# Performance work log

Hardware: AMD Instinct MI355X
Metric: run time of the kernel (lower is better)

## Reference

```python
"""Hybrid bidirectional encoder block: parallel MLA + windowed-GQA mixers with Griffin-style gated merge,
squared-ReLU MLP, adaLN conditioning, T5 relative bias (shared), final RMSNorm.

Inputs:
  x         (BATCH, SEQ, D_MODEL) float32  residual stream
  c         (BATCH, D_MODEL)      float32  per-sequence conditioning vector
  positions (BATCH, SEQ)          int32    absolute token positions (offset + arange)
  per-layer weights stacked on a leading DEPTH axis; rel_bias and norm_final shared.
Output:
  (BATCH, SEQ, D_MODEL)
"""
import math
import jax, jax.numpy as jnp
from jax import lax
import numpy as np

D_MODEL = 1024
BATCH = 8
SEQ = 4096
DEPTH = 1

MLA_HEADS = 8
MLA_NOPE = 128
MLA_ROPE = 64
MLA_V = 128
Q_LORA = 384
KV_LORA = 256
ROPE_THETA = 10000.0
SWA_HEADS = 8
SWA_KV_HEADS = 2
SWA_HEAD_DIM = 128
WINDOW = 128
BLOCK = 128
N_BUCKETS = 32
MAX_DISTANCE = 128
D_FF = 4 * D_MODEL
N_BRANCHES = 2
N_MOD = 6
EPS = 1e-6
NEG_INF = -1e30

SPLITS = (Q_LORA, KV_LORA, MLA_ROPE,
          SWA_HEADS * SWA_HEAD_DIM, SWA_KV_HEADS * SWA_HEAD_DIM, SWA_KV_HEADS * SWA_HEAD_DIM,
          N_BRANCHES * D_MODEL)
D_IN = sum(SPLITS)


def rmsnorm(x, g):
    xf = x.astype(jnp.float32)
    y = xf * lax.rsqrt(jnp.mean(xf * xf, axis=-1, keepdims=True) + EPS) * g.astype(jnp.float32)
    return y.astype(x.dtype)


def rope_angles(pos, dim):
    inv = ROPE_THETA ** (-jnp.arange(0, dim, 2, dtype=jnp.float32) / dim)
    ang = pos.astype(jnp.float32)[..., None] * inv
    return jnp.cos(ang), jnp.sin(ang)


def apply_rope(x, cos, sin):
    half = x.shape[-1] // 2
    x1 = x[..., :half].astype(jnp.float32)
    x2 = x[..., half:].astype(jnp.float32)
    out = jnp.concatenate([x1 * cos - x2 * sin, x2 * cos + x1 * sin], axis=-1)
    return out.astype(x.dtype)


def t5_bucket(rel):
    half = N_BUCKETS // 2
    max_exact = half // 2
    ret = jnp.where(rel > 0, half, 0)
    n = jnp.abs(rel)
    nf = jnp.maximum(n, 1).astype(jnp.float32)
    large = max_exact + (jnp.log(nf / max_exact) / math.log(MAX_DISTANCE / max_exact)
                         * (half - max_exact)).astype(jnp.int32)
    large = jnp.minimum(large, half - 1)
    return ret + jnp.where(n < max_exact, n, large)


def mla_branch(cq, ckv, kr, pos, q_norm, w_uq, kv_norm, w_ukv):
    B, S, _ = cq.shape
    nb = S // BLOCK
    q = (rmsnorm(cq, q_norm) @ w_uq).reshape(B, S, MLA_HEADS, MLA_NOPE + MLA_ROPE)
    q_nope, q_rope = q[..., :MLA_NOPE], q[..., MLA_NOPE:]
    kv = (rmsnorm(ckv, kv_norm) @ w_ukv).reshape(B, S, MLA_HEADS, MLA_NOPE + MLA_V)
    k_nope, v = kv[..., :MLA_NOPE], kv[..., MLA_NOPE:]
    cos, sin = rope_angles(pos, MLA_ROPE)
    q_rope = apply_rope(q_rope, cos[:, :, None], sin[:, :, None])
    k_rope = apply_rope(kr, cos, sin)
    scale = (MLA_NOPE + MLA_ROPE) ** -0.5
    qn_b = q_nope.reshape(B, nb, BLOCK, MLA_HEADS, MLA_NOPE).transpose(1, 0, 2, 3, 4)
    qr_b = q_rope.reshape(B, nb, BLOCK, MLA_HEADS, MLA_ROPE).transpose(1, 0, 2, 3, 4)

    def attend(args):
        qn, qr = args
        s = (jnp.einsum('bqhd,bkhd->bhqk', qn, k_nope)
             + jnp.einsum('bqhr,bkr->bhqk', qr, k_rope))
        p = jax.nn.softmax(s.astype(jnp.float32) * scale, axis=-1).astype(v.dtype)
        return jnp.einsum('bhqk,bkhd->bqhd', p, v)

    o = lax.map(attend, (qn_b, qr_b))
    return o.transpose(1, 0, 2, 3, 4).reshape(B, S, MLA_HEADS * MLA_V)


def swa_branch(q, k, v, pos, rel_bias, sink):
    B, S, _ = q.shape
    nb = S // BLOCK
    G = SWA_HEADS // SWA_KV_HEADS
    span = BLOCK + 2 * WINDOW
    q = q.reshape(B, S, SWA_KV_HEADS, G, SWA_HEAD_DIM) * (SWA_HEAD_DIM ** -0.5)
    k = k.reshape(B, S, SWA_KV_HEADS, SWA_HEAD_DIM)
    v = v.reshape(B, S, SWA_KV_HEADS, SWA_HEAD_DIM)
    pad = ((0, 0), (WINDOW, WINDOW), (0, 0), (0, 0))
    kp = jnp.pad(k, pad)
    vp = jnp.pad(v, pad)
    posp = jnp.pad(pos, ((0, 0), (WINDOW, WINDOW)))
    validp = jnp.pad(jnp.ones((S,), dtype=bool), (WINDOW, WINDOW))
    q_b = q.reshape(B, nb, BLOCK, SWA_KV_HEADS, G, SWA_HEAD_DIM).transpose(1, 0, 2, 3, 4, 5)
    pq_b = pos.reshape(B, nb, BLOCK).transpose(1, 0, 2)
    starts = jnp.arange(nb, dtype=jnp.int32) * BLOCK
    bias_tab = rel_bias.astype(jnp.float32)
    sink_f = sink.astype(jnp.float32).reshape(1, SWA_KV_HEADS, G, 1, 1)

    def attend(args):
        qb, pqb, start = args
        kb = lax.dynamic_slice_in_dim(kp, start, span, axis=1)
        vb = lax.dynamic_slice_in_dim(vp, start, span, axis=1)
        pk = lax.dynamic_slice_in_dim(posp, start, span, axis=1)
        ok = lax.dynamic_slice_in_dim(validp, start, span, axis=0)
        rel = pk[:, None, :] - pqb[:, :, None]
        mask = ok[None, None, :] & (jnp.abs(rel) <= WINDOW)
        bias = bias_tab[t5_bucket(rel)]
        bias = bias.transpose(0, 3, 1, 2).reshape(B, SWA_KV_HEADS, G, BLOCK, span)
        s = jnp.einsum('bqngd,bknd->bngqk', qb, kb).astype(jnp.float32) + bias
        s = jnp.where(mask[:, None, None], s, NEG_INF)
        sk = jnp.broadcast_to(sink_f, (B, SWA_KV_HEADS, G, BLOCK, 1))
        p = jax.nn.softmax(jnp.concatenate([s, sk], axis=-1), axis=-1)[..., :-1]
        return jnp.einsum('bngqk,bknd->bqngd', p.astype(vb.dtype), vb)

    o = lax.map(attend, (q_b, pq_b, starts))
    return o.transpose(1, 0, 2, 3, 4, 5).reshape(B, S, SWA_HEADS * SWA_HEAD_DIM)


def setup_inputs(seed: int = 0) -> dict:
    key = jax.random.key(seed)
    ks = jax.random.split(key, 24)
    D = D_MODEL
    f32 = jnp.float32

    def w(k, shape, fan_in, gain=1.0):
        return jax.random.normal(k, shape, f32) * (gain * fan_in ** -0.5)

    def gain(k, shape):
        return 1.0 + 0.01 * jax.random.normal(k, shape, f32)

    x = jax.random.normal(ks[0], (BATCH, SEQ, D), f32)
    c = jax.random.normal(ks[1], (BATCH, D), f32)
    offset = jax.random.randint(ks[2], (BATCH, 1), 0, 1024, dtype=jnp.int32)
    positions = offset + jnp.arange(SEQ, dtype=jnp.int32)[None, :]
    return {
        "x": x,
        "c": c,
        "positions": positions,
        "w_ada": w(ks[3], (DEPTH, D, N_MOD * D), D, 0.1),
        "b_ada": 0.01 * jax.random.normal(ks[4], (DEPTH, N_MOD * D), f32),
        "norm_mix": gain(ks[5], (DEPTH, D)),
        "w_in": w(ks[6], (DEPTH, D, D_IN), D),
        "q_norm": gain(ks[7], (DEPTH, Q_LORA)),
        "w_uq": w(ks[8], (DEPTH, Q_LORA, MLA_HEADS * (MLA_NOPE + MLA_ROPE)), Q_LORA),
        "kv_norm": gain(ks[9], (DEPTH, KV_LORA)),
        "w_ukv": w(ks[10], (DEPTH, KV_LORA, MLA_HEADS * (MLA_NOPE + MLA_V)), KV_LORA),
        "rel_bias": 0.5 * jax.random.normal(ks[11], (N_BUCKETS, SWA_HEADS), f32),
        "sink": 0.5 * jax.random.normal(ks[12], (DEPTH, SWA_HEADS), f32),
        "w_o_mla": w(ks[13], (DEPTH, MLA_HEADS * MLA_V, D), MLA_HEADS * MLA_V),
        "w_o_swa": w(ks[14], (DEPTH, SWA_HEADS * SWA_HEAD_DIM, D), SWA_HEADS * SWA_HEAD_DIM),
        "w_out": w(ks[15], (DEPTH, D, D), D),
        "norm_mlp": gain(ks[16], (DEPTH, D)),
        "w_ff1": w(ks[17], (DEPTH, D, D_FF), D),
        "w_ff2": w(ks[18], (DEPTH, D_FF, D), D_FF),
        "norm_final": gain(ks[19], (D,)),
    }


def reference(x, c, positions, w_ada, b_ada, norm_mix, w_in, q_norm, w_uq, kv_norm, w_ukv,
              rel_bias, sink, w_o_mla, w_o_swa, w_out, norm_mlp, w_ff1, w_ff2, norm_final):
    B, S, D = x.shape
    split_idx = [int(i) for i in np.cumsum(SPLITS)[:-1]]
    c_act = jax.nn.silu(c)
    for l in range(DEPTH):
        mod = c_act @ w_ada[l] + b_ada[l]
        sh1, sc1, g1, sh2, sc2, g2 = jnp.split(mod, N_MOD, axis=-1)

        h = rmsnorm(x, norm_mix[l]) * (1.0 + sc1[:, None, :]) + sh1[:, None, :]
        proj = h @ w_in[l]
        cq, ckv, kr, qs, ks_, vs, gates = jnp.split(proj, split_idx, axis=-1)
        y_a = mla_branch(cq, ckv, kr, positions, q_norm[l], w_uq[l], kv_norm[l], w_ukv[l]) @ w_o_mla[l]
        y_b = swa_branch(qs, ks_, vs, positions, rel_bias, sink[l]) @ w_o_swa[l]
        gates = jax.nn.sigmoid(gates.astype(jnp.float32)).astype(x.dtype).reshape(B, S, N_BRANCHES, D)
        merged = gates[:, :, 0] * y_a + gates[:, :, 1] * y_b
        x = x + g1[:, None, :] * (merged @ w_out[l])

        h = rmsnorm(x, norm_mlp[l]) * (1.0 + sc2[:, None, :]) + sh2[:, None, :]
        ff = jnp.square(jax.nn.relu(h @ w_ff1[l])) @ w_ff2[l]
        x = x + g2[:, None, :] * ff
    return rmsnorm(x, norm_final)
```

## Files before the change

### kernel.hip

```cpp
#include <hip/hip_runtime.h>
#include <hip/hip_bf16.h>
#include <cstdio>
#include <cstdint>

#ifndef DBG_MIX_SCALE
#define DBG_MIX_SCALE 1.0f
#endif
#ifndef MK_N_LAUNCHES
#define MK_N_LAUNCHES 1
#endif

constexpr int BATCH = 8, SEQ = 4096, DM = 1024, M = BATCH * SEQ;
constexpr int QL = 384, KVL = 256, LATP = 640;
constexpr int MH = 8, NOPE = 128, ROPE = 64, QKD = NOPE + ROPE, VD = 128;
constexpr int SH = 8, SKVH = 2, SHD = 128;
constexpr int DFF = 4096, DIN = 4288, DINP = 4352, NMOD = 6 * DM;
constexpr float EPS = 1e-6f, LOG2E = 1.4426950408889634f;
constexpr float C2_MLA = 0.07216878364870323f * LOG2E;
constexpr float C2_SWA = 0.08838834764831845f * LOG2E;

namespace pg8 {
#define PG8_LAS __attribute__((address_space(3)))
typedef unsigned short bf16_t;
typedef short bf16x8 __attribute__((ext_vector_type(8)));
typedef float f32x4 __attribute__((ext_vector_type(4)));
typedef float f32x2 __attribute__((ext_vector_type(2)));
typedef unsigned u32x4 __attribute__((ext_vector_type(4)));
constexpr int BM = 256, BK = 64, HALF = 128, HTB = HALF * BK * 2, STAGE_BYTES = 8 * HTB, NXCD = 8, WGM = 8;

__host__ __device__ __forceinline__ int lds_byte(int r, int c) { const int st = (r >> 4) * 2 + (c >> 5), rr = r & 15, cc = c & 31, ob = rr * 64 + cc * 2; return st * 1024 + (ob ^ (((ob >> 9) & 1) << 5)); }
__host__ __device__ __forceinline__ void stage_rc(int b, int& R, int& C) { const int st = b / 1024, sb = b % 1024, swz = sb ^ (((sb >> 9) & 1) << 5); R = (st >> 1) * 16 + swz / 64; C = (st & 1) * 32 + (swz % 64) / 2; }
__host__ __device__ __forceinline__ int perm32(int rho) { const int n = rho >> 4, i = rho & 15; return 8 * (i >> 2) + 4 * n + (i & 3); }

struct Unit { int pm, pn; };
struct Gemm { const bf16_t* A; const bf16_t* Bt; int lda, K; };

struct StaticOrder {
    int nM, nN, nwg, G, c;
    __host__ __device__ void init(int M_, int N_, int G_, int c_) { nM = M_ / BM; nN = N_ / BM; nwg = nM * nN; G = G_; c = c_; }
    __host__ __device__ bool next(int i, Unit& u) const {
        const long L = (long)i * G + c; if (L >= nwg) return false;
        int wgid = (int)L; { const int q = nwg / NXCD, r = nwg % NXCD, xcd = wgid % NXCD, off = wgid / NXCD; wgid = (xcd < r ? xcd * (q + 1) : r * (q + 1) + (xcd - r) * q) + off; }
        const int nig = WGM * nN, gid = wgid / nig, fm = gid * WGM, gsz = (nM - fm) < WGM ? (nM - fm) : WGM;
        u.pm = fm + ((wgid % nig) % gsz); u.pn = (wgid % nig) / gsz; return true;
    }
};
struct PairOrder {
    StaticOrder so;
    __host__ __device__ bool next(int i, Unit& u) const { Unit t; if (!so.next(i >> 1, t)) return false; const int s = i & 1; u.pm = t.pm + s * so.nM; u.pn = t.pn + s * so.nN; return true; }
};

__device__ __forceinline__ unsigned cvt_pk_bf16(float lo, float hi) { unsigned r; asm volatile("v_cvt_pk_bf16_f32 %0, %1, %2" : "=v"(r) : "v"(lo), "v"(hi)); return r; }
__device__ __forceinline__ u32x4 pack8(const f32x4 a, const f32x4 b) { u32x4 w; w.x = cvt_pk_bf16(a[0], a[1]); w.y = cvt_pk_bf16(a[2], a[3]); w.z = cvt_pk_bf16(b[0], b[1]); w.w = cvt_pk_bf16(b[2], b[3]); return w; }
__device__ __forceinline__ void unpack8(const u32x4 w, f32x4& a, f32x4& b) {
    a[0] = __uint_as_float(w.x << 16); a[1] = __uint_as_float(w.x & 0xffff0000u); a[2] = __uint_as_float(w.y << 16); a[3] = __uint_as_float(w.y & 0xffff0000u);
    b[0] = __uint_as_float(w.z << 16); b[1] = __uint_as_float(w.z & 0xffff0000u); b[2] = __uint_as_float(w.w << 16); b[3] = __uint_as_float(w.w & 0xffff0000u); }

typedef f32x4 Acc[2][2][4][2];
typedef unsigned u32x2 __attribute__((ext_vector_type(2)));
__device__ __forceinline__ unsigned pack4_u8(const f32x4 g) {
    const unsigned a = (unsigned)__builtin_rintf(g[0] * 255.f), b = (unsigned)__builtin_rintf(g[1] * 255.f), c = (unsigned)__builtin_rintf(g[2] * 255.f), d = (unsigned)__builtin_rintf(g[3] * 255.f);
    return a | (b << 8) | (c << 16) | (d << 24); }
__device__ __forceinline__ f32x4 unpack4_u8(unsigned w) {
    f32x4 r; r[0] = (float)(w & 255u); r[1] = (float)((w >> 8) & 255u); r[2] = (float)((w >> 16) & 255u); r[3] = (float)(w >> 24); return r * (1.f / 255.f); }

struct EpiProj {
    bf16_t *LAT, *KR, *QS, *KS, *VS; unsigned char* GT; float *ssq_q, *ssq_kv; const float* cs;
    __device__ __forceinline__ void operator()(const Acc& acc, const Unit& u, int wr, int wc, int fr, int fq) const {
        const int pn = u.pn, row0 = u.pm * BM + wr * 64 + fr, cl = wc * 32 + 8 * fq;
        if (pn <= 2) {
#pragma unroll
            for (int bj = 0; bj < 2; ++bj) {
// ... 29 lines not shown
                for (int m = 0; m < 4; ++m) { bf16_t* rowp = base + (size_t)(row0 + ai * HALF + m * 16) * ldc + colt + cl;
#pragma unroll
                    for (int bj = 0; bj < 2; ++bj) *(u32x4*)(rowp + bj * HALF) = pack8(acc[ai][bj][m][0] * sc, acc[ai][bj][m][1] * sc); }
        } else {
            const int colt = (pn - 9) * 256;
#pragma unroll
            for (int ai = 0; ai < 2; ++ai)
#pragma unroll
                for (int m = 0; m < 4; ++m) { unsigned char* rowp = GT + (size_t)(row0 + ai * HALF + m * 16) * 2048 + colt + cl;
#pragma unroll
                    for (int bj = 0; bj < 2; ++bj) { f32x4 v[2];
#pragma unroll
                        for (int n = 0; n < 2; ++n)
#pragma unroll
                            for (int j = 0; j < 4; ++j) v[n][j] = __builtin_amdgcn_rcpf(1.f + __builtin_amdgcn_exp2f(-LOG2E * acc[ai][bj][m][n][j]));
                        *(u32x2*)(rowp + bj * HALF) = (u32x2){pack4_u8(v[0]), pack4_u8(v[1])}; } }
        }
    }
};
struct EpiQ {
    bf16_t* Qm; const float* ssq_q; const float* cs;
    __device__ __forceinline__ void operator()(const Acc& acc, const Unit& u, int wr, int wc, int fr, int fq) const {
        const int row0 = u.pm * BM + wr * 64 + fr;
#pragma unroll
        for (int bj = 0; bj < 2; ++bj) {
            const int gc = u.pn * 256 + bj * 128 + wc * 32, j0 = gc % QKD; const bool rope = j0 >= NOPE; const int p0 = (j0 - NOPE) + 8 * fq;
#pragma unroll
            for (int ai = 0; ai < 2; ++ai)
#pragma unroll
                for (int m = 0; m < 4; ++m) { const int row = row0 + ai * HALF + m * 16;
                    const float rs = __builtin_amdgcn_rsqf(ssq_q[row] * (1.f / QL) + EPS) * C2_MLA;
                    f32x4 v0 = acc[ai][bj][m][0] * rs, v1 = acc[ai][bj][m][1] * rs;
                    if (rope) { const f32x4 c0 = *(const f32x4*)(cs + (size_t)row * 64 + p0), c1 = *(const f32x4*)(cs + (size_t)row * 64 + p0 + 4); f32x4 o0, o1;
                        o0[0] = v0[0] * c0[0] - v0[1] * c0[1]; o0[1] = v0[1] * c0[0] + v0[0] * c0[1]; o0[2] = v0[2] * c0[2] - v0[3] * c0[3]; o0[3] = v0[3] * c0[2] + v0[2] * c0[3];
                        o1[0] = v1[0] * c1[0] - v1[1] * c1[1]; o1[1] = v1[1] * c1[0] + v1[0] * c1[1]; o1[2] = v1[2] * c1[2] - v1[3] * c1[3]; o1[3] = v1[3] * c1[2] + v1[2] * c1[3];
                        v0 = o0; v1 = o1; }
                    *(u32x4*)(Qm + (size_t)row * (MH * QKD) + gc + 8 * fq) = pack8(v0, v1);
                    asm volatile("" ::: "memory"); }
        }
    }
};
struct EpiKV {
    bf16_t* KN; bf16_t* VM; const float* ssq_kv;
    __device__ __forceinline__ void operator()(const Acc& acc, const Unit& u, int wr, int wc, int fr, int fq) const {
        const int row0 = u.pm * BM + wr * 64 + fr, col0 = u.pn * HALF + wc * 32 + 8 * fq;
#pragma unroll
        for (int ai = 0; ai < 2; ++ai)
#pragma unroll
            for (int m = 0; m < 4; ++m) { const int row = row0 + ai * HALF + m * 16; const float rs = __builtin_amdgcn_rsqf(ssq_kv[row] * (1.f / KVL) + EPS);
#pragma unroll
                for (int bj = 0; bj < 2; ++bj) *(u32x4*)((bj ? VM : KN) + (size_t)row * DM + col0) = pack8(acc[ai][bj][m][0] * rs, acc[ai][bj][m][1] * rs); }
    }
};
struct EpiMerge {
    const unsigned char* GT; bf16_t* T; bf16_t* MG; int s;
    __device__ __forceinline__ void operator()(const Acc& acc, const Unit& u, int wr, int wc, int fr, int fq) const {
        const int pm = u.pm, pn = u.pn;
        const int row0 = pm * BM + wr * 64 + fr, col0 = pn * BM + wc * 32 + 8 * fq;
#pragma unroll
        for (int ai = 0; ai < 2; ++ai)
#pragma unroll
            for (int m = 0; m < 4; ++m) { const int row = row0 + ai * HALF + m * 16;
#pragma unroll
                for (int bj = 0; bj < 2; ++bj) { const int col = col0 + bj * HALF; const u32x2 gw = *(const u32x2*)(GT + (size_t)row * 2048 + s * DM + col); const f32x4 g0 = unpack4_u8(gw.x), g1 = unpack4_u8(gw.y);
                    f32x4 v0 = acc[ai][bj][m][0] * g0, v1 = acc[ai][bj][m][1] * g1;
                    if (s == 0) *(u32x4*)(T + (size_t)row * DM + col) = pack8(v0, v1);
                    else { f32x4 t0, t1; unpack8(*(const u32x4*)(T + (size_t)row * DM + col), t0, t1); *(u32x4*)(MG + (size_t)row * DM + col) = pack8((v0 + t0) * DBG_MIX_SCALE, (v1 + t1) * DBG_MIX_SCALE); } } }
    }
};
struct EpiResid {
    const float* base; float* out; const float* gmod;
    __device__ __forceinline__ void operator()(const Acc& acc, const Unit& u, int wr, int wc, int fr, int fq) const {
        const int row0 = u.pm * BM + wr * 64 + fr, col0 = u.pn * BM + wc * 32 + 8 * fq; const float* gb = gmod + (size_t)((u.pm * BM) / SEQ) * NMOD;
        f32x4 gv[2][2];
#pragma unroll
        for (int bj = 0; bj < 2; ++bj)
#pragma unroll
            for (int n = 0; n < 2; ++n) gv[bj][n] = *(const f32x4*)(gb + col0 + bj * HALF + 4 * n);
#pragma unroll
        for (int ai = 0; ai < 2; ++ai)
#pragma unroll
            for (int m = 0; m < 4; ++m) { const size_t off = (size_t)(row0 + ai * HALF + m * 16) * DM + col0;
#pragma unroll
                for (int bj = 0; bj < 2; ++bj)
#pragma unroll
                    for (int n = 0; n < 2; ++n) { const f32x4 b = *(const f32x4*)(base + off + bj * HALF + 4 * n); *(f32x4*)(out + off + bj * HALF + 4 * n) = b + gv[bj][n] * acc[ai][bj][m][n]; }
                if (m & 1) asm volatile("" ::: "memory"); }
    }
};
struct EpiRelu2 {
    bf16_t* U;
    __device__ __forceinline__ void operator()(const Acc& acc, const Unit& u, int wr, int wc, int fr, int fq) const {
        const int row0 = u.pm * BM + wr * 64 + fr, col0 = u.pn * BM + wc * 32 + 8 * fq;
#pragma unroll
        for (int ai = 0; ai < 2; ++ai)
#pragma unroll
            for (int m = 0; m < 4; ++m) { bf16_t* rowp = U + (size_t)(row0 + ai * HALF + m * 16) * DFF + col0;
#pragma unroll
                for (int bj = 0; bj < 2; ++bj) { f32x4 v[2];
#pragma unroll
                    for (int n = 0; n < 2; ++n)
#pragma unroll
                        for (int j = 0; j < 4; ++j) { const float r = fmaxf(acc[ai][bj][m][n][j], 0.f); v[n][j] = r * r; }
                    *(u32x4*)(rowp + bj * HALF) = pack8(v[0], v[1]); } }
    }
};

template <class Epi, class Sched, bool ALIGN_EPI>
__device__ __forceinline__ void gemm_phase(PG8_LAS unsigned char* lds, const Gemm g, const Sched& S, const Epi& E) {
    int tid_ = threadIdx.x; asm volatile("" : "+v"(tid_));
    const int tid = tid_, wid = __builtin_amdgcn_readfirstlane(tid >> 6), lane = tid & 63, wr = wid >> 2, wc = wid & 3, fr = lane & 15, fq = lane >> 4;
    const int K = g.K, nt = K / BK;
    unsigned voffA[2], voffB[2];
#pragma unroll
    for (int i = 0; i < 2; ++i) { int R, C; stage_rc(tid * 16 + i * 8192, R, C); const int Rb = (R & ~31) + perm32(R & 31);
        voffA[i] = (unsigned)(R * g.lda + C) * 2u; voffB[i] = (unsigned)(Rb * K + C) * 2u; }
    const size_t kstep = (size_t)(BK * 2);
    const size_t hA = (size_t)HALF * g.lda * 2, hB = (size_t)HALF * K * 2, tA = 2 * hA, tB = 2 * hB;
    const unsigned ldsw = (unsigned)wid * 1024u;
    const int aoff = lds_byte(wr * 64 + fr, fq * 8), boff = lds_byte(wc * 32 + fr, fq * 8);
#define PG8_SA(b, h) (((b) * 2 + (h)) * HTB)
#define PG8_SB(b, h) ((4 + (b) * 2 + (h)) * HTB)
#define PG8_STAGE(bufoff, gbase, voff) do { _Pragma("unroll") for (int _i = 0; _i < 2; ++_i) \
        __builtin_amdgcn_global_load_lds((const unsigned*)((const char*)(gbase) + (voff)[_i]), (PG8_LAS unsigned*)(lds + (bufoff) + ldsw + _i * 8192), 16, 0, 0); } while (0)
#define PG8_LDA(dst, b, h) do { _Pragma("unroll") for (int m = 0; m < 4; ++m) _Pragma("unroll") for (int k = 0; k < 2; ++k) dst[m][k] = *(const PG8_LAS bf16x8*)(lds + PG8_SA(b, h) + aoff + m * 2048 + k * 1024); } while (0)
#define PG8_LDB(dst, b, h) do { _Pragma("unroll") for (int n = 0; n < 2; ++n) _Pragma("unroll") for (int k = 0; k < 2; ++k) dst[n][k] = *(const PG8_LAS bf16x8*)(lds + PG8_SB(b, h) + boff + n * 2048 + k * 1024); } while (0)
// ... 218 lines not shown
  finishSM(pA0, pA1, alA, l_reg, pa0, pa1, pa2, pa3); SBAR();
  pv_d0(o, vb0, pa0, pa1, pa2, pa3); partialSM<MODE == 1>(pB0, pB1, m_reg, mnB, alB, kp_l + (NT - 1) * KVBLK, qpos, bt_l, hi);
  __syncthreads(); RESC(alB);
  finishSM(pB0, pB1, alB, l_reg, pa0, pa1, pa2, pa3); SBAR();
  pv_d0(o, vb0 + SHM_V, pa0, pa1, pa2, pa3);
  if (hi == 0) li_l[r32] = l_reg; asm volatile("s_waitcnt lgkmcnt(0)" ::: "memory");
  float rli[16];
#pragma unroll
  for (int r = 0; r < 16; ++r) rli[r] = __builtin_amdgcn_rcpf(li_l[crow(r, hi)]);
#pragma unroll
  for (int r = 0; r < 16; ++r) { const int orow = crow(r, hi);
#pragma unroll
    for (int d0 = 0; d0 < 4; ++d0) { const float v = o[d0][r] * rli[r]; const unsigned u = __float_as_uint(v); Ow[(long)orow * ldo + d0 * 32 + r32] = (bf16)((u + 0x7fffu + ((u >> 16) & 1u)) >> 16); } }
#undef SLOAD
#undef SWRITE
#undef SWAIT
#undef RESC
}
#undef SBAR
}

constexpr int NWAVES = 8;
constexpr int N_LAUNCHES = MK_N_LAUNCHES;
constexpr int PER_PHASE = 12;
static_assert(N_LAUNCHES == 1 || N_LAUNCHES == PER_PHASE, "MK_N_LAUNCHES is 1 or 12");

constexpr size_t MiB = 1u << 20;
constexpr size_t WS_CTL = 0, CTL_ZERO_BYTES = 1 * MiB;
constexpr size_t CTL_SSQQ = 64 * 1024, CTL_SSQKV = 192 * 1024, CTL_MOD = 320 * 1024;
constexpr size_t WS_BT = 1 * MiB, WS_CS = 2 * MiB;
constexpr size_t WS_SMALL = 1 * MiB + 64 * 1024;
constexpr size_t WS_WIN = 10 * MiB, WS_WUQ = 19 * MiB, WS_WUKV = 21 * MiB, WS_WO2 = 22 * MiB, WS_WOUT = 26 * MiB, WS_W1 = 28 * MiB, WS_W2 = 36 * MiB;
constexpr size_t WS_XN = 44 * MiB;
constexpr size_t WS_KN = 44 * MiB;
constexpr size_t WS_QS = 108 * MiB;
constexpr size_t WS_KS = 172 * MiB, WS_VS = 188 * MiB, WS_KR = 204 * MiB;
constexpr size_t WS_GT = 208 * MiB;
constexpr size_t WS_LAT = 272 * MiB;
constexpr size_t WS_OA = 272 * MiB;
constexpr size_t WS_QM = 336 * MiB, WS_VM = 432 * MiB;
constexpr size_t WS_T = 336 * MiB, WS_MG = 400 * MiB;
constexpr size_t WS_X1 = 44 * MiB;
constexpr size_t WS_H2 = 172 * MiB;
constexpr size_t WS_U = 236 * MiB;
constexpr size_t WS_END = 496 * MiB;
constexpr int CW_BAR = 4096;

constexpr int RING_OFF = 0, RING_BYTES = 131072;
constexpr int LDSCTL_OFF = RING_BYTES, MISC_OFF = LDSCTL_OFF + 320;
constexpr int LDS_BYTES = 147456;
static_assert(att::L_END <= RING_BYTES, "attention LDS");

// ... 104 lines not shown
        f32x4 g = ((const GAS f32x4*)gain)[lane + 64 * j]; f32x4 y = v[j] * rstd * g;
        if (msc) { const f32x4 a = ((const GAS f32x4*)msc)[lane + 64 * j], b = ((const GAS f32x4*)msh)[lane + 64 * j]; y = y * (a + 1.f) + b; }
        if constexpr (TO_BF16) ((GAS unsigned long long*)orow)[lane + 64 * j] = (unsigned long long)pk2(y.x, y.y) | ((unsigned long long)pk2(y.z, y.w) << 32);
        else ((GAS f32x4*)orow)[lane + 64 * j] = y;
    }
}

struct Args { const float* in[20]; float* out; unsigned char* ws; int ph_lo, ph_hi, li, pad; };

__global__ void __launch_bounds__(NWAVES * 64, 2) fwd(Args args) {
    extern __shared__ __attribute__((aligned(16))) unsigned char lds[];
    LAS unsigned char* const L = (LAS unsigned char*)lds;
    volatile LAS unsigned* const MISC = (volatile LAS unsigned*)(L + MISC_OFF);
    const int tid = threadIdx.x, lane = tid & 63, wave = __builtin_amdgcn_readfirstlane(tid >> 6);
    const int G = gridDim.x; const int bx = blockIdx.x; const int vcu = (G % 8 == 0) ? (bx % 8) * (G / 8) + bx / 8 : bx;
    unsigned char* const ws = args.ws;
    gu32* const ctl = (gu32*)(ws + WS_CTL);
    const float* x = args.in[0]; const float* cvec = args.in[1]; const int* positions = (const int*)args.in[2];
    const float* w_ada = args.in[3]; const float* b_ada = args.in[4]; const float* norm_mix = args.in[5]; const float* w_in = args.in[6];
    const float* q_norm = args.in[7]; const float* w_uq = args.in[8]; const float* kv_norm = args.in[9]; const float* w_ukv = args.in[10];
    const float* rel_bias = args.in[11]; const float* sink = args.in[12]; const float* w_o_mla = args.in[13]; const float* w_o_swa = args.in[14];
    const float* w_out = args.in[15]; const float* norm_mlp = args.in[16]; const float* w_ff1 = args.in[17]; const float* w_ff2 = args.in[18]; const float* norm_final = args.in[19];
    float* const out = args.out;
    float* const SSQQ = (float*)(ws + CTL_SSQQ); float* const SSQKV = (float*)(ws + CTL_SSQKV); float* const MOD = (float*)(ws + CTL_MOD);
    float* const BT = (float*)(ws + WS_BT); float* const CS = (float*)(ws + WS_CS);
    float* const c_nmix = (float*)(ws + WS_SMALL); float* const c_nmlp = c_nmix + DM; float* const c_nfin = c_nmix + 2 * DM; float* const c_sink = c_nmix + 3 * DM; int* const c_pos = (int*)(ws + WS_SMALL + 16384);
    bf16* const Win_t = (bf16*)(ws + WS_WIN); bf16* const Wuq_t = (bf16*)(ws + WS_WUQ); bf16* const Wukv_t = (bf16*)(ws + WS_WUKV); bf16* const Wo2_t = (bf16*)(ws + WS_WO2);
    bf16* const Wout_t = (bf16*)(ws + WS_WOUT); bf16* const W1_t = (bf16*)(ws + WS_W1); bf16* const W2_t = (bf16*)(ws + WS_W2);
    bf16* const XN = (bf16*)(ws + WS_XN); bf16* const KN = (bf16*)(ws + WS_KN); bf16* const VM = (bf16*)(ws + WS_VM); bf16* const OA = (bf16*)(ws + WS_OA); bf16* const H2 = (bf16*)(ws + WS_H2);
    bf16* const QS = (bf16*)(ws + WS_QS); bf16* const KS = (bf16*)(ws + WS_KS); bf16* const VS = (bf16*)(ws + WS_VS); bf16* const KR = (bf16*)(ws + WS_KR);
    bf16* const LAT = (bf16*)(ws + WS_LAT); bf16* const QM = (bf16*)(ws + WS_QM);
    bf16* const TB = (bf16*)(ws + WS_T); bf16* const MG = (bf16*)(ws + WS_MG); bf16* const UB = (bf16*)(ws + WS_U);
    unsigned char* const GT = ws + WS_GT; float* const X1 = (float*)(ws + WS_X1);

    for (int u = tid; u < (LDS_BYTES - LDSCTL_OFF) / 4; u += NWAVES * 64) ((LAS unsigned*)(L + LDSCTL_OFF))[u] = 0u;
    __syncthreads();
    XcdBarrier bar; bar.bar = (unsigned*)(ctl + CW_BAR); bar.x = 0; bar.st = nullptr;
    if (N_LAUNCHES == 1) bar = xcd_barrier_post((unsigned*)(ctl + CW_BAR), MISC + 8);
#define GRID_BAR() do { if (N_LAUNCHES == 1) xcd_barrier(bar); } while (0)
    const int lo = args.ph_lo, hi = args.ph_hi;
#define IN(k) (lo <= (k) && (k) < hi)
#define BOTH(k) (IN(k) && IN((k) + 1))
    const int gw = vcu * NWAVES + wave, NGW = G * NWAVES;

    if (IN(0)) {
        LAS float* scr = (LAS float*)(L + RING_OFF + wave * 16384);
        constexpr int I_IN = (DM / 64) * (DIN / 32), I_UQ = (QL / 64) * (MH * QKD / 32), I_UKV = (KVL / 64) * (2048 / 32), I_O = (DM / 64) * (DM / 32), I_1 = (DM / 64) * (DFF / 32), I_2 = (DFF / 64) * (DM / 32);
        constexpr int NITEMS = I_IN + I_UQ + I_UKV + 3 * I_O + I_1 + I_2;
        for (int it = gw; it < NITEMS; it += NGW) {
// ... 13 lines not shown
#pragma unroll
            for (int b = 0; b < 8; ++b) { const float cv = cvec[b * DM + ks * 64 + lane]; ca[b] = cv / (1.f + __expf(-cv)); a[b] = 0.f; }
#pragma unroll 8
            for (int kk = 0; kk < 64; ++kk) { const float w = w_ada[(size_t)(ks * 64 + kk) * NMOD + n];
#pragma unroll
                for (int b = 0; b < 8; ++b) a[b] += __uint_as_float(__builtin_amdgcn_readlane(__float_as_uint(ca[b]), kk)) * w; }
            const float bb = ks == 0 ? b_ada[n] : 0.f;
#pragma unroll
            for (int b = 0; b < 8; ++b) (void)__hip_atomic_fetch_add(MOD + b * NMOD + n, a[b] + bb, __ATOMIC_RELAXED, __HIP_MEMORY_SCOPE_AGENT);
        }
        for (int idx = bx * 512 + tid; idx < M * 32; idx += G * 512) { const int row = idx >> 5, i = idx & 31;
            const float inv = powf(10000.0f, -(float)(2 * i) / 64.0f); const float ang = (float)positions[row] * inv;
            const double ad = (double)ang; const double kq = rint(ad * 0.15915494309189535); const float rr = (float)(ad - kq * 6.283185307179586);
            CS[2 * idx] = cosf(rr); CS[2 * idx + 1] = sinf(rr); }
        for (int i = bx * 512 + tid; i < M; i += G * 512) c_pos[i] = positions[i];
        if (bx == 1) { for (int i = tid; i < DM; i += 512) { c_nmix[i] = norm_mix[i]; c_nmlp[i] = norm_mlp[i]; c_nfin[i] = norm_final[i]; } if (tid < SH) c_sink[tid] = sink[tid] * LOG2E; }
        if (bx == 0) for (int idx = tid; idx < SH * 257; idx += 512) { const int h = idx / 257, ri = idx % 257, rel = ri - 128, n = rel < 0 ? -rel : rel;
            int bk = n < 8 ? n : 8 + (31 - __clz(n * n)) - 6; if (n >= 8 && bk > 15) bk = 15; if (rel > 0) bk += 16;
            BT[h * 260 + ri] = rel_bias[bk * SH + h] * LOG2E; }
        if (BOTH(0)) GRID_BAR();
    }
    if (IN(1)) {
        int lane_ = lane; asm volatile("" : "+v"(lane_));
        for (int m = gw; m < M; m += NGW) { const float* mb = MOD + (size_t)(m / SEQ) * NMOD; norm_row<true>(x + (size_t)m * DM, c_nmix, mb + DM, mb, XN + (size_t)m * DM, lane_); }
        if (BOTH(1)) GRID_BAR();
    }
    if (IN(2)) {
        pg8::Gemm g{XN, Win_t, DM, DM}; pg8::StaticOrder S; S.init(M, DINP, G, bx);
        pg8::EpiProj E{LAT, KR, QS, KS, VS, GT, SSQQ, SSQKV, CS};
        pg8::gemm_phase<pg8::EpiProj, pg8::StaticOrder, true>(L + RING_OFF, g, S, E);
        if (BOTH(2)) GRID_BAR();
    }
    if (IN(3)) {
        { pg8::Gemm g{LAT, Wuq_t, LATP, QL}; pg8::StaticOrder S; S.init(M, MH * QKD, G, bx); pg8::EpiQ E{QM, SSQQ, CS};
          pg8::gemm_phase<pg8::EpiQ, pg8::StaticOrder, true>(L + RING_OFF, g, S, E); }
        { pg8::Gemm g{LAT + QL, Wukv_t, LATP, KVL}; pg8::StaticOrder S; S.init(M, 2048, G, bx); pg8::EpiKV E{KN, VM, SSQKV};
          pg8::gemm_phase<pg8::EpiKV, pg8::StaticOrder, true>(L + RING_OFF, g, S, E); }
        if (BOTH(3)) GRID_BAR();
    }
    if (IN(4)) {
        int lane_ = lane; asm volatile("" : "+v"(lane_));
        const int r32 = lane_ & 31, hi5 = lane_ >> 5;
        const int xg = vcu / 32, li = vcu % 32;
        for (int i = 0; i < 4; ++i) {
            const int b = xg, blk = li, kvh = i >> 1, hp = i & 1, h = kvh * 4 + hp * 2 + (wave >> 2);
            const int klo = blk * 128 - 128 < 0 ? 0 : blk * 128 - 128, khi = blk * 128 + 256 > SEQ ? SEQ : blk * 128 + 256, NT = (khi - klo) / 64;
            const int qrow = b * SEQ + blk * 128 + 32 * (wave & 3);
            const att::bf16* Qw = QS + (size_t)(qrow + r32) * DM + h * SHD + hi5 * 8;
            const att::bf16* Kh = KS + (size_t)(b * SEQ + klo) * 256 + kvh * SHD; const att::bf16* Vh = VS + (size_t)(b * SEQ + klo) * 256 + kvh * SHD;
            att::bf16* Ow = QS + (size_t)qrow * DM + h * SHD;
            att::attn_unit<1, 1>(Qw, Kh, Vh, nullptr, Ow, NT, (char*)lds + RING_OFF, c_sink[h], 1.f, c_pos[qrow + r32], c_pos + b * SEQ + klo, khi - klo, BT + (kvh * 4 + hp * 2) * 260);
        }
        for (int i = 0; i < 4; ++i) {
            const int b = xg, h = (li >> 4) * 4 + i, qb = li & 15;
            const int qrow = b * SEQ + qb * 256 + 32 * wave;
            const att::bf16* Qw = QM + (size_t)(qrow + r32) * (MH * QKD) + h * QKD + hi5 * 8;
            const att::bf16* Kh = KN + (size_t)(b * SEQ) * DM + h * NOPE; const att::bf16* Vh = VM + (size_t)(b * SEQ) * DM + h * VD; const att::bf16* KRh = KR + (size_t)(b * SEQ) * ROPE;
            att::bf16* Ow = OA + (size_t)qrow * DM + h * VD;
            att::attn_unit<0, 1>(Qw, Kh, Vh, KRh, Ow, SEQ / 64, (char*)lds + RING_OFF, -1e30f, 0.f, 0, nullptr, 0, nullptr);
        }
        __syncthreads();
        if (BOTH(4)) GRID_BAR();
    }
    if (IN(5)) {
        pg8::Gemm g{OA, Wo2_t, DM, DM}; pg8::StaticOrder S; S.init(M, DM, G, bx);
        pg8::EpiMerge E{GT, TB, MG, 0};
        pg8::gemm_phase<pg8::EpiMerge, pg8::StaticOrder, true>(L + RING_OFF, g, S, E);
        if (BOTH(5)) GRID_BAR();
    }
    if (IN(6)) {
        pg8::Gemm g{QS, Wo2_t + (size_t)DM * DM, DM, DM}; pg8::StaticOrder S; S.init(M, DM, G, bx);
        pg8::EpiMerge E{GT, TB, MG, 1};
        pg8::gemm_phase<pg8::EpiMerge, pg8::StaticOrder, true>(L + RING_OFF, g, S, E);
        if (BOTH(6)) GRID_BAR();
    }
    if (IN(7)) {
        pg8::Gemm g{MG, Wout_t, DM, DM}; pg8::StaticOrder S; S.init(M, DM, G, bx);
        pg8::EpiResid E{x, X1, MOD + 2 * DM};
        pg8::gemm_phase<pg8::EpiResid, pg8::StaticOrder, true>(L + RING_OFF, g, S, E);
        if (BOTH(7)) GRID_BAR();
    }
    if (IN(8)) {
        int lane_ = lane; asm volatile("" : "+v"(lane_));
        for (int m = gw; m < M; m += NGW) { const float* mb = MOD + (size_t)(m / SEQ) * NMOD; norm_row<true>(X1 + (size_t)m * DM, c_nmlp, mb + 4 * DM, mb + 3 * DM, H2 + (size_t)m * DM, lane_); }
        if (BOTH(8)) GRID_BAR();
    }
    if (IN(9)) {
        pg8::Gemm g{H2, W1_t, DM, DM}; pg8::StaticOrder S; S.init(M, DFF, G, bx);
        pg8::EpiRelu2 E{UB};
        pg8::gemm_phase<pg8::EpiRelu2, pg8::StaticOrder, true>(L + RING_OFF, g, S, E);
        if (BOTH(9)) GRID_BAR();
    }
    if (IN(10)) {
        pg8::Gemm g{UB, W2_t, DFF, DFF}; pg8::StaticOrder S; S.init(M, DM, G, bx);
        pg8::EpiResid E{X1, X1, MOD + 5 * DM};
        pg8::gemm_phase<pg8::EpiResid, pg8::StaticOrder, true>(L + RING_OFF, g, S, E);
        if (BOTH(10)) GRID_BAR();
    }
    if (IN(11)) {
        int lane_ = lane; asm volatile("" : "+v"(lane_));
        for (int m = gw; m < M; m += NGW) norm_row<false>(X1 + (size_t)m * DM, c_nfin, nullptr, nullptr, out + (size_t)m * DM, lane_);
        if (N_LAUNCHES == 1) {
            if (xb_ld((unsigned*)(ctl + CW_BAR) + XB_TMO) != 0u) { VM_WAIT(); __syncthreads(); const float q = __builtin_nanf("");
                for (int m = gw; m < M; m += NGW) { GAS f32x4* o = (GAS f32x4*)(out + (size_t)m * DM) + lane_;
#pragma unroll
                    for (int j = 0; j < 4; ++j) o[64 * j] = (f32x4){q, q, q, q}; } }
        }
    }
#undef IN
#undef BOTH
#undef GRID_BAR
}

extern "C" void kernel_launch(void* const* d_in, const int* in_sizes, int n_in, void* d_out, int out_size, void* d_ws, size_t ws_size, hipStream_t stream) {
    static int grid = 0;
    if (grid == 0) {
        if (n_in != 20 || in_sizes[0] != M * DM || out_size != M * DM || ws_size < WS_END) {
            fprintf(stderr, "kernel_launch: built for 20 inputs, x/out of %d floats, >= %zu bytes of workspace; got n_in %d, in0 %d, out %d, ws %zu; nothing launched\n", M * DM, (size_t)WS_END, n_in, n_in > 0 ? in_sizes[0] : -1, out_size, ws_size);
            grid = -1; return; }
        int dev = 0, cus = 0, per_cu = 0;
        if (hipGetDevice(&dev) != hipSuccess || hipDeviceGetAttribute(&cus, hipDeviceAttributeMultiprocessorCount, dev) != hipSuccess) { fprintf(stderr, "kernel_launch: device query failed\n"); grid = -1; return; }
        if (hipFuncSetAttribute((const void*)fwd, hipFuncAttributeMaxDynamicSharedMemorySize, LDS_BYTES) != hipSuccess) { fprintf(stderr, "kernel_launch: hipFuncSetAttribute failed\n"); grid = -1; return; }
// ... 19 lines not shown
```

Baseline: 2.186 ms.

## Fold MLP RMSNorm into residual epilogue and merge both output-projection GEMMs into one phase

Removes the standalone MLP-norm phase. The w_out residual epilogue now writes a gain-scaled bf16 copy of X1 and accumulates per-row sums of squares atomically. The FF1 epilogue then applies the rsqrt scale and a precomputed shift vector (shift times w_ff1, built in phase 1). The two Wo projections (MLA and SWA) run as interleaved pairs in one phase, which drops a grid barrier. The Q and merge epilogues also hoist their loads. The risks are atomic contention, a change in rounding from applying the norm after the GEMM, and a pairing scheme that relies on a fixed workspace layout between OA and QS.

```diff
diff --git a/kernel.hip b/kernel.hip
--- a/kernel.hip
+++ b/kernel.hip
@@ -46,8 +46,8 @@
     }
 };
 struct PairOrder {
-    StaticOrder so;
-    __host__ __device__ bool next(int i, Unit& u) const { Unit t; if (!so.next(i >> 1, t)) return false; const int s = i & 1; u.pm = t.pm + s * so.nM; u.pn = t.pn + s * so.nN; return true; }
+    StaticOrder so; int dpm;
+    __host__ __device__ bool next(int i, Unit& u) const { Unit t; if (!so.next(i >> 1, t)) return false; const int s = i & 1; u.pm = t.pm + s * dpm; u.pn = t.pn + s * so.nN; return true; }
 };
 
 __device__ __forceinline__ unsigned cvt_pk_bf16(float lo, float hi) { unsigned r; asm volatile("v_cvt_pk_bf16_f32 %0, %1, %2" : "=v"(r) : "v"(lo), "v"(hi)); return r; }
@@ -123,21 +123,31 @@
     bf16_t* Qm; const float* ssq_q; const float* cs;
     __device__ __forceinline__ void operator()(const Acc& acc, const Unit& u, int wr, int wc, int fr, int fq) const {
         const int row0 = u.pm * BM + wr * 64 + fr;
+        float rs[2][4];
+#pragma unroll
+        for (int ai = 0; ai < 2; ++ai)
+#pragma unroll
+            for (int m = 0; m < 4; ++m) rs[ai][m] = __builtin_amdgcn_rsqf(ssq_q[row0 + ai * HALF + m * 16] * (1.f / QL) + EPS) * C2_MLA;
 #pragma unroll
         for (int bj = 0; bj < 2; ++bj) {
             const int gc = u.pn * 256 + bj * 128 + wc * 32, j0 = gc % QKD; const bool rope = j0 >= NOPE; const int p0 = (j0 - NOPE) + 8 * fq;
-#pragma unroll
-            for (int ai = 0; ai < 2; ++ai)
-#pragma unroll
-                for (int m = 0; m < 4; ++m) { const int row = row0 + ai * HALF + m * 16;
-                    const float rs = __builtin_amdgcn_rsqf(ssq_q[row] * (1.f / QL) + EPS) * C2_MLA;
-                    f32x4 v0 = acc[ai][bj][m][0] * rs, v1 = acc[ai][bj][m][1] * rs;
-                    if (rope) { const f32x4 c0 = *(const f32x4*)(cs + (size_t)row * 64 + p0), c1 = *(const f32x4*)(cs + (size_t)row * 64 + p0 + 4); f32x4 o0, o1;
-                        o0[0] = v0[0] * c0[0] - v0[1] * c0[1]; o0[1] = v0[1] * c0[0] + v0[0] * c0[1]; o0[2] = v0[2] * c0[2] - v0[3] * c0[3]; o0[3] = v0[3] * c0[2] + v0[2] * c0[3];
-                        o1[0] = v1[0] * c1[0] - v1[1] * c1[1]; o1[1] = v1[1] * c1[0] + v1[0] * c1[1]; o1[2] = v1[2] * c1[2] - v1[3] * c1[3]; o1[3] = v1[3] * c1[2] + v1[2] * c1[3];
-                        v0 = o0; v1 = o1; }
-                    *(u32x4*)(Qm + (size_t)row * (MH * QKD) + gc + 8 * fq) = pack8(v0, v1);
-                    asm volatile("" ::: "memory"); }
+            if (rope) {
+#pragma unroll
+                for (int ai = 0; ai < 2; ++ai) { f32x4 c0[4], c1[4];
+#pragma unroll
+                    for (int m = 0; m < 4; ++m) { const int row = row0 + ai * HALF + m * 16; c0[m] = *(const f32x4*)(cs + (size_t)row * 64 + p0); c1[m] = *(const f32x4*)(cs + (size_t)row * 64 + p0 + 4); }
+#pragma unroll
+                    for (int m = 0; m < 4; ++m) { const int row = row0 + ai * HALF + m * 16; const f32x4 v0 = acc[ai][bj][m][0] * rs[ai][m], v1 = acc[ai][bj][m][1] * rs[ai][m]; f32x4 o0, o1;
+                        o0[0] = v0[0] * c0[m][0] - v0[1] * c0[m][1]; o0[1] = v0[1] * c0[m][0] + v0[0] * c0[m][1]; o0[2] = v0[2] * c0[m][2] - v0[3] * c0[m][3]; o0[3] = v0[3] * c0[m][2] + v0[2] * c0[m][3];
+                        o1[0] = v1[0] * c1[m][0] - v1[1] * c1[m][1]; o1[1] = v1[1] * c1[m][0] + v1[0] * c1[m][1]; o1[2] = v1[2] * c1[m][2] - v1[3] * c1[m][3]; o1[3] = v1[3] * c1[m][2] + v1[2] * c1[m][3];
+                        *(u32x4*)(Qm + (size_t)row * (MH * QKD) + gc + 8 * fq) = pack8(o0, o1); } }
+            } else {
+#pragma unroll
+                for (int ai = 0; ai < 2; ++ai)
+#pragma unroll
+                    for (int m = 0; m < 4; ++m) { const int row = row0 + ai * HALF + m * 16;
+                        *(u32x4*)(Qm + (size_t)row * (MH * QKD) + gc + 8 * fq) = pack8(acc[ai][bj][m][0] * rs[ai][m], acc[ai][bj][m][1] * rs[ai][m]); }
+            }
         }
     }
 };
@@ -154,55 +164,85 @@
     }
 };
 struct EpiMerge {
-    const unsigned char* GT; bf16_t* T; bf16_t* MG; int s;
+    const unsigned char* GT; bf16_t* T; bf16_t* MG; int dpm, nN;
     __device__ __forceinline__ void operator()(const Acc& acc, const Unit& u, int wr, int wc, int fr, int fq) const {
-        const int pm = u.pm, pn = u.pn;
+        const int s = u.pn >= nN ? 1 : 0, pm = u.pm - s * dpm, pn = u.pn - s * nN;
         const int row0 = pm * BM + wr * 64 + fr, col0 = pn * BM + wc * 32 + 8 * fq;
 #pragma unroll
         for (int ai = 0; ai < 2; ++ai)
 #pragma unroll
-            for (int m = 0; m < 4; ++m) { const int row = row0 + ai * HALF + m * 16;
-#pragma unroll
-                for (int bj = 0; bj < 2; ++bj) { const int col = col0 + bj * HALF; const u32x2 gw = *(const u32x2*)(GT + (size_t)row * 2048 + s * DM + col); const f32x4 g0 = unpack4_u8(gw.x), g1 = unpack4_u8(gw.y);
-                    f32x4 v0 = acc[ai][bj][m][0] * g0, v1 = acc[ai][bj][m][1] * g1;
-                    if (s == 0) *(u32x4*)(T + (size_t)row * DM + col) = pack8(v0, v1);
-                    else { f32x4 t0, t1; unpack8(*(const u32x4*)(T + (size_t)row * DM + col), t0, t1); *(u32x4*)(MG + (size_t)row * DM + col) = pack8((v0 + t0) * DBG_MIX_SCALE, (v1 + t1) * DBG_MIX_SCALE); } } }
+            for (int mh = 0; mh < 2; ++mh) {
+                u32x2 gw[2][2];
+#pragma unroll
+                for (int mm = 0; mm < 2; ++mm)
+#pragma unroll
+                    for (int bj = 0; bj < 2; ++bj) gw[mm][bj] = *(const u32x2*)(GT + (size_t)(row0 + ai * HALF + (2 * mh + mm) * 16) * 2048 + s * DM + col0 + bj * HALF);
+                if (s == 0) {
+#pragma unroll
+                    for (int mm = 0; mm < 2; ++mm)
+#pragma unroll
+                        for (int bj = 0; bj < 2; ++bj) { const int m = 2 * mh + mm;
+                            *(u32x4*)(T + (size_t)(row0 + ai * HALF + m * 16) * DM + col0 + bj * HALF) = pack8(acc[ai][bj][m][0] * unpack4_u8(gw[mm][bj].x), acc[ai][bj][m][1] * unpack4_u8(gw[mm][bj].y)); }
+                } else {
+                    u32x4 tw[2][2];
+#pragma unroll
+                    for (int mm = 0; mm < 2; ++mm)
+#pragma unroll
+                        for (int bj = 0; bj < 2; ++bj) tw[mm][bj] = *(const u32x4*)(T + (size_t)(row0 + ai * HALF + (2 * mh + mm) * 16) * DM + col0 + bj * HALF);
+#pragma unroll
+                    for (int mm = 0; mm < 2; ++mm)
+#pragma unroll
+                        for (int bj = 0; bj < 2; ++bj) { const int m = 2 * mh + mm; f32x4 t0, t1; unpack8(tw[mm][bj], t0, t1);
+                            *(u32x4*)(MG + (size_t)(row0 + ai * HALF + m * 16) * DM + col0 + bj * HALF) = pack8(acc[ai][bj][m][0] * unpack4_u8(gw[mm][bj].x) + t0, acc[ai][bj][m][1] * unpack4_u8(gw[mm][bj].y) + t1); }
+                }
+                asm volatile("" ::: "memory");
+            }
     }
 };
 struct EpiResid {
     const float* base; float* out; const float* gmod;
+    bf16_t* XG; const float* gcol; float* ssq;
     __device__ __forceinline__ void operator()(const Acc& acc, const Unit& u, int wr, int wc, int fr, int fq) const {
-        const int row0 = u.pm * BM + wr * 64 + fr, col0 = u.pn * BM + wc * 32 + 8 * fq; const float* gb = gmod + (size_t)((u.pm * BM) / SEQ) * NMOD;
-        f32x4 gv[2][2];
+        const int row0 = u.pm * BM + wr * 64 + fr, col0 = u.pn * BM + wc * 32 + 8 * fq; const int b = (u.pm * BM) / SEQ; const float* gb = gmod + (size_t)b * NMOD;
+        f32x4 gv[2][2], gc[2][2];
 #pragma unroll
         for (int bj = 0; bj < 2; ++bj)
 #pragma unroll
-            for (int n = 0; n < 2; ++n) gv[bj][n] = *(const f32x4*)(gb + col0 + bj * HALF + 4 * n);
+            for (int n = 0; n < 2; ++n) { gv[bj][n] = *(const f32x4*)(gb + col0 + bj * HALF + 4 * n); if (XG) gc[bj][n] = *(const f32x4*)(gcol + (size_t)b * DM + col0 + bj * HALF + 4 * n); }
 #pragma unroll
         for (int ai = 0; ai < 2; ++ai)
 #pragma unroll
-            for (int m = 0; m < 4; ++m) { const size_t off = (size_t)(row0 + ai * HALF + m * 16) * DM + col0;
-#pragma unroll
-                for (int bj = 0; bj < 2; ++bj)
-#pragma unroll
-                    for (int n = 0; n < 2; ++n) { const f32x4 b = *(const f32x4*)(base + off + bj * HALF + 4 * n); *(f32x4*)(out + off + bj * HALF + 4 * n) = b + gv[bj][n] * acc[ai][bj][m][n]; }
+            for (int m = 0; m < 4; ++m) { const int row = row0 + ai * HALF + m * 16; const size_t off = (size_t)row * DM + col0; float sq = 0.f;
+#pragma unroll
+                for (int bj = 0; bj < 2; ++bj) { f32x4 o[2];
+#pragma unroll
+                    for (int n = 0; n < 2; ++n) { const f32x4 bs = *(const f32x4*)(base + off + bj * HALF + 4 * n); o[n] = bs + gv[bj][n] * acc[ai][bj][m][n]; *(f32x4*)(out + off + bj * HALF + 4 * n) = o[n]; }
+                    if (XG) { sq += (o[0][0] * o[0][0] + o[0][1] * o[0][1]) + (o[0][2] * o[0][2] + o[0][3] * o[0][3]) + (o[1][0] * o[1][0] + o[1][1] * o[1][1]) + (o[1][2] * o[1][2] + o[1][3] * o[1][3]);
+                        *(u32x4*)(XG + off + bj * HALF) = pack8(o[0] * gc[bj][0], o[1] * gc[bj][1]); } }
+                if (XG) { sq += __shfl_xor(sq, 16); sq += __shfl_xor(sq, 32); if (fq == 0) (void)__hip_atomic_fetch_add(ssq + row, sq, __ATOMIC_RELAXED, __HIP_MEMORY_SCOPE_AGENT); }
                 if (m & 1) asm volatile("" ::: "memory"); }
     }
 };
 struct EpiRelu2 {
-    bf16_t* U;
+    bf16_t* U; const float* ssq; const float* cvec;
     __device__ __forceinline__ void operator()(const Acc& acc, const Unit& u, int wr, int wc, int fr, int fq) const {
-        const int row0 = u.pm * BM + wr * 64 + fr, col0 = u.pn * BM + wc * 32 + 8 * fq;
+        const int row0 = u.pm * BM + wr * 64 + fr, col0 = u.pn * BM + wc * 32 + 8 * fq; const float* cb = cvec + (size_t)((u.pm * BM) / SEQ) * DFF;
+        f32x4 cv[2][2];
+#pragma unroll
+        for (int bj = 0; bj < 2; ++bj)
+#pragma unroll
+            for (int n = 0; n < 2; ++n) cv[bj][n] = *(const f32x4*)(cb + col0 + bj * HALF + 4 * n);
 #pragma unroll
         for (int ai = 0; ai < 2; ++ai)
 #pragma unroll
-            for (int m = 0; m < 4; ++m) { bf16_t* rowp = U + (size_t)(row0 + ai * HALF + m * 16) * DFF + col0;
+            for (int m = 0; m < 4; ++m) { const int row = row0 + ai * HALF + m * 16; bf16_t* rowp = U + (size_t)row * DFF + col0;
+                const float rs = __builtin_amdgcn_rsqf(ssq[row] * (1.f / DM) + EPS);
 #pragma unroll
                 for (int bj = 0; bj < 2; ++bj) { f32x4 v[2];
 #pragma unroll
                     for (int n = 0; n < 2; ++n)
 #pragma unroll
-                        for (int j = 0; j < 4; ++j) { const float r = fmaxf(acc[ai][bj][m][n][j], 0.f); v[n][j] = r * r; }
+                        for (int j = 0; j < 4; ++j) { const float r = fmaxf(acc[ai][bj][m][n][j] * rs + cv[bj][n][j], 0.f); v[n][j] = r * r; }
                     *(u32x4*)(rowp + bj * HALF) = pack8(v[0], v[1]); } }
     }
 };
@@ -467,12 +507,12 @@
 
 constexpr int NWAVES = 8;
 constexpr int N_LAUNCHES = MK_N_LAUNCHES;
-constexpr int PER_PHASE = 12;
-static_assert(N_LAUNCHES == 1 || N_LAUNCHES == PER_PHASE, "MK_N_LAUNCHES is 1 or 12");
+constexpr int PER_PHASE = 10;
+static_assert(N_LAUNCHES == 1 || N_LAUNCHES == PER_PHASE, "MK_N_LAUNCHES is 1 or 10");
 
 constexpr size_t MiB = 1u << 20;
 constexpr size_t WS_CTL = 0, CTL_ZERO_BYTES = 1 * MiB;
-constexpr size_t CTL_SSQQ = 64 * 1024, CTL_SSQKV = 192 * 1024, CTL_MOD = 320 * 1024;
+constexpr size_t CTL_SSQQ = 64 * 1024, CTL_SSQKV = 192 * 1024, CTL_MOD = 320 * 1024, CTL_SSQ2 = 512 * 1024;
 constexpr size_t WS_BT = 1 * MiB, WS_CS = 2 * MiB;
 constexpr size_t WS_SMALL = 1 * MiB + 64 * 1024;
 constexpr size_t WS_WIN = 10 * MiB, WS_WUQ = 19 * MiB, WS_WUKV = 21 * MiB, WS_WO2 = 22 * MiB, WS_WOUT = 26 * MiB, WS_W1 = 28 * MiB, WS_W2 = 36 * MiB;
@@ -623,9 +663,10 @@
     const float* rel_bias = args.in[11]; const float* sink = args.in[12]; const float* w_o_mla = args.in[13]; const float* w_o_swa = args.in[14];
     const float* w_out = args.in[15]; const float* norm_mlp = args.in[16]; const float* w_ff1 = args.in[17]; const float* w_ff2 = args.in[18]; const float* norm_final = args.in[19];
     float* const out = args.out;
-    float* const SSQQ = (float*)(ws + CTL_SSQQ); float* const SSQKV = (float*)(ws + CTL_SSQKV); float* const MOD = (float*)(ws + CTL_MOD);
+    float* const SSQQ = (float*)(ws + CTL_SSQQ); float* const SSQKV = (float*)(ws + CTL_SSQKV); float* const MOD = (float*)(ws + CTL_MOD); float* const SSQ2 = (float*)(ws + CTL_SSQ2);
     float* const BT = (float*)(ws + WS_BT); float* const CS = (float*)(ws + WS_CS);
     float* const c_nmix = (float*)(ws + WS_SMALL); float* const c_nmlp = c_nmix + DM; float* const c_nfin = c_nmix + 2 * DM; float* const c_sink = c_nmix + 3 * DM; int* const c_pos = (int*)(ws + WS_SMALL + 16384);
+    float* const GC2 = (float*)(ws + WS_SMALL + 144 * 1024); float* const C2V = (float*)(ws + WS_SMALL + 192 * 1024);
     bf16* const Win_t = (bf16*)(ws + WS_WIN); bf16* const Wuq_t = (bf16*)(ws + WS_WUQ); bf16* const Wukv_t = (bf16*)(ws + WS_WUKV); bf16* const Wo2_t = (bf16*)(ws + WS_WO2);
     bf16* const Wout_t = (bf16*)(ws + WS_WOUT); bf16* const W1_t = (bf16*)(ws + WS_W1); bf16* const W2_t = (bf16*)(ws + WS_W2);
     bf16* const XN = (bf16*)(ws + WS_XN); bf16* const KN = (bf16*)(ws + WS_KN); bf16* const VM = (bf16*)(ws + WS_VM); bf16* const OA = (bf16*)(ws + WS_OA); bf16* const H2 = (bf16*)(ws + WS_H2);
@@ -685,6 +726,24 @@
     }
     if (IN(1)) {
         int lane_ = lane; asm volatile("" : "+v"(lane_));
+        for (int i = bx * 512 + tid; i < BATCH * DM; i += G * 512) GC2[i] = c_nmlp[i & (DM - 1)] * (1.f + MOD[(size_t)(i >> 10) * NMOD + 4 * DM + (i & (DM - 1))]);
+        {
+            LAS float* part = (LAS float*)(L + RING_OFF);
+            const int c = tid & 15, ks = tid >> 4, n0 = bx * 16;
+            if (n0 < DFF) { float a[8];
+#pragma unroll
+                for (int b = 0; b < 8; ++b) a[b] = 0.f;
+                for (int kk = 0; kk < 32; ++kk) { const int k = ks * 32 + kk; const float w = w_ff1[(size_t)k * DFF + n0 + c];
+#pragma unroll
+                    for (int b = 0; b < 8; ++b) a[b] += MOD[(size_t)b * NMOD + 3 * DM + k] * w; }
+#pragma unroll
+                for (int b = 0; b < 8; ++b) part[(ks * 8 + b) * 16 + c] = a[b]; }
+            __syncthreads();
+            if (n0 < DFF && tid < 128) { const int b = tid >> 4; float sum = 0.f;
+                for (int k2 = 0; k2 < 32; ++k2) sum += part[(k2 * 8 + b) * 16 + c];
+                C2V[(size_t)b * DFF + n0 + c] = sum; }
+            __syncthreads();
+        }
         for (int m = gw; m < M; m += NGW) { const float* mb = MOD + (size_t)(m / SEQ) * NMOD; norm_row<true>(x + (size_t)m * DM, c_nmix, mb + DM, mb, XN + (size_t)m * DM, lane_); }
         if (BOTH(1)) GRID_BAR();
     }
@@ -726,41 +785,30 @@
         if (BOTH(4)) GRID_BAR();
     }
     if (IN(5)) {
-        pg8::Gemm g{OA, Wo2_t, DM, DM}; pg8::StaticOrder S; S.init(M, DM, G, bx);
-        pg8::EpiMerge E{GT, TB, MG, 0};
-        pg8::gemm_phase<pg8::EpiMerge, pg8::StaticOrder, true>(L + RING_OFF, g, S, E);
+        pg8::Gemm g{OA, Wo2_t, DM, DM}; pg8::PairOrder S; S.so.init(M, DM, G, bx); S.dpm = (int)(((long)WS_QS - (long)WS_OA) / (long)(256 * DM * 2));
+        pg8::EpiMerge E{GT, TB, MG, S.dpm, DM / 256};
+        pg8::gemm_phase<pg8::EpiMerge, pg8::PairOrder, true>(L + RING_OFF, g, S, E);
         if (BOTH(5)) GRID_BAR();
     }
     if (IN(6)) {
-        pg8::Gemm g{QS, Wo2_t + (size_t)DM * DM, DM, DM}; pg8::StaticOrder S; S.init(M, DM, G, bx);
-        pg8::EpiMerge E{GT, TB, MG, 1};
-        pg8::gemm_phase<pg8::EpiMerge, pg8::StaticOrder, true>(L + RING_OFF, g, S, E);
+        pg8::Gemm g{MG, Wout_t, DM, DM}; pg8::StaticOrder S; S.init(M, DM, G, bx);
+        pg8::EpiResid E{x, X1, MOD + 2 * DM, H2, GC2, SSQ2};
+        pg8::gemm_phase<pg8::EpiResid, pg8::StaticOrder, true>(L + RING_OFF, g, S, E);
         if (BOTH(6)) GRID_BAR();
     }
     if (IN(7)) {
-        pg8::Gemm g{MG, Wout_t, DM, DM}; pg8::StaticOrder S; S.init(M, DM, G, bx);
-        pg8::EpiResid E{x, X1, MOD + 2 * DM};
+        pg8::Gemm g{H2, W1_t, DM, DM}; pg8::StaticOrder S; S.init(M, DFF, G, bx);
+        pg8::EpiRelu2 E{UB, SSQ2, C2V};
+        pg8::gemm_phase<pg8::EpiRelu2, pg8::StaticOrder, true>(L + RING_OFF, g, S, E);
+        if (BOTH(7)) GRID_BAR();
+    }
+    if (IN(8)) {
+        pg8::Gemm g{UB, W2_t, DFF, DFF}; pg8::StaticOrder S; S.init(M, DM, G, bx);
+        pg8::EpiResid E{X1, X1, MOD + 5 * DM, nullptr, nullptr, nullptr};
         pg8::gemm_phase<pg8::EpiResid, pg8::StaticOrder, true>(L + RING_OFF, g, S, E);
-        if (BOTH(7)) GRID_BAR();
-    }
-    if (IN(8)) {
-        int lane_ = lane; asm volatile("" : "+v"(lane_));
-        for (int m = gw; m < M; m += NGW) { const float* mb = MOD + (size_t)(m / SEQ) * NMOD; norm_row<true>(X1 + (size_t)m * DM, c_nmlp, mb + 4 * DM, mb + 3 * DM, H2 + (size_t)m * DM, lane_); }
         if (BOTH(8)) GRID_BAR();
     }
     if (IN(9)) {
-        pg8::Gemm g{H2, W1_t, DM, DM}; pg8::StaticOrder S; S.init(M, DFF, G, bx);
-        pg8::EpiRelu2 E{UB};
-        pg8::gemm_phase<pg8::EpiRelu2, pg8::StaticOrder, true>(L + RING_OFF, g, S, E);
-        if (BOTH(9)) GRID_BAR();
-    }
-    if (IN(10)) {
-        pg8::Gemm g{UB, W2_t, DFF, DFF}; pg8::StaticOrder S; S.init(M, DM, G, bx);
-        pg8::EpiResid E{X1, X1, MOD + 5 * DM};
-        pg8::gemm_phase<pg8::EpiResid, pg8::StaticOrder, true>(L + RING_OFF, g, S, E);
-        if (BOTH(10)) GRID_BAR();
-    }
-    if (IN(11)) {
         int lane_ = lane; asm volatile("" : "+v"(lane_));
         for (int m = gw; m < M; m += NGW) norm_row<false>(X1 + (size_t)m * DM, c_nfin, nullptr, nullptr, out + (size_t)m * DM, lane_);
         if (N_LAUNCHES == 1) {
```

After: 2.136 ms. -2.3%, faster.
